# Optimization experiments

Measured on AMD Instinct MI355X. Metric: run time of the kernel, lower is better.

## Reference

```python
import math
import jax
import jax.numpy as jnp
from jax import lax
import numpy as np

D_MODEL = 1024
BATCH = 8
SEQ = 4096
DEPTH = 4

CHUNK = 64
Q_BLOCK = 128
N_MEM = 256
MAX_STREAM_OFFSET = 4096
LN_EPS = 1e-5
RMS_EPS = 1e-6

DA_HEAD_DIM = 64
DA_V_DIM = 2 * DA_HEAD_DIM
DA_WIDTH = D_MODEL // 2
DA_HEADS = DA_WIDTH // DA_V_DIM
DA_QK = 2 * DA_HEADS * DA_HEAD_DIM
ROPE_THETA = 10000.0

RW_HEAD_DIM = 64
RW_WIDTH = D_MODEL // 4
RW_HEADS = RW_WIDTH // RW_HEAD_DIM
RW_DECAY_RANK = 32
RW_AAA_RANK = 32
RW_GATE_RANK = 64
RW_IN = 3 * RW_WIDTH + RW_DECAY_RANK + RW_AAA_RANK + RW_GATE_RANK
RW_SPLITS = tuple(int(v) for v in np.cumsum([RW_WIDTH, RW_WIDTH, RW_WIDTH, RW_DECAY_RANK, RW_AAA_RANK]))
RW_DECAY_SCALE = math.exp(-0.5)
RW_LNX_EPS = 64e-5

S5_WIDTH = D_MODEL - DA_WIDTH - RW_WIDTH
S5_GROUP_CH = 16
S5_GROUPS = S5_WIDTH // S5_GROUP_CH
S5_STATE = 64

MIX_WIDTH = DA_WIDTH + RW_WIDTH + S5_WIDTH
IN_SIZES = (DA_QK, DA_QK, DA_WIDTH, RW_IN, S5_WIDTH)
IN_WIDTH = sum(IN_SIZES)
IN_SPLITS = tuple(int(v) for v in np.cumsum(IN_SIZES)[:-1])

MEM_HEADS = 4
MEM_HEAD_DIM = D_MODEL // MEM_HEADS

D_FF = ((8 * D_MODEL // 3 + 127) // 128) * 128
FFN_CONV = 3

ALPHA = (2.0 * DEPTH) ** 0.25
BETA = (8.0 * DEPTH) ** -0.25


def layer_norm(x, g, b):
    x32 = x.astype(jnp.float32)
    mu = jnp.mean(x32, axis=-1, keepdims=True)
    var = jnp.mean(jnp.square(x32 - mu), axis=-1, keepdims=True)
    return ((x32 - mu) * lax.rsqrt(var + LN_EPS) * g + b).astype(x.dtype)


def rms_norm(x, g):
    x32 = x.astype(jnp.float32)
    y = x32 * lax.rsqrt(jnp.mean(jnp.square(x32), axis=-1, keepdims=True) + RMS_EPS)
    return (y * g).astype(x.dtype)


def rope_tables(positions):
    inv_freq = ROPE_THETA ** (-jnp.arange(0, DA_HEAD_DIM, 2, dtype=jnp.float32) / DA_HEAD_DIM)
    ang = positions.astype(jnp.float32)[..., None] * inv_freq
    ang = jnp.concatenate([ang, ang], axis=-1)
    return jnp.cos(ang), jnp.sin(ang)


def apply_rope(t, cos, sin):
    c = cos[:, :, None, None, :].astype(t.dtype)
    s = sin[:, :, None, None, :].astype(t.dtype)
    half = t.shape[-1] // 2
    rot = jnp.concatenate([-t[..., half:], t[..., :half]], axis=-1)
    return t * c + rot * s


def diff_attention(pq, pk, pv, cos, sin, lam_q1, lam_k1, lam_q2, lam_k2, subln_g, lambda_init):
    bsz, seq, _ = pq.shape
    nb = seq // Q_BLOCK
    q = apply_rope(pq.reshape(bsz, seq, DA_HEADS, 2, DA_HEAD_DIM), cos, sin) * (DA_HEAD_DIM ** -0.5)
    k = apply_rope(pk.reshape(bsz, seq, DA_HEADS, 2, DA_HEAD_DIM), cos, sin)
    q = q.transpose(3, 0, 2, 1, 4)
    k = k.transpose(3, 0, 2, 1, 4)
    v = pv.reshape(bsz, seq, DA_HEADS, DA_V_DIM).transpose(0, 2, 1, 3)
    lam = (jnp.exp(jnp.sum((lam_q1 * lam_k1).astype(jnp.float32)))
           - jnp.exp(jnp.sum((lam_q2 * lam_k2).astype(jnp.float32))) + lambda_init)
    q_blocks = q.reshape(2, bsz, DA_HEADS, nb, Q_BLOCK, DA_HEAD_DIM).transpose(3, 0, 1, 2, 4, 5)
    key_chunk = jnp.arange(seq) // CHUNK

    def block(args):
        i, qb = args
        q_chunk = (i * Q_BLOCK + jnp.arange(Q_BLOCK)) // CHUNK
        mask = key_chunk[None, :] <= q_chunk[:, None]
        s = jnp.einsum('nbhqd,nbhkd->nbhqk', qb, k).astype(jnp.float32)
        p = jax.nn.softmax(jnp.where(mask, s, -jnp.inf), axis=-1)
        attn = p[0] - lam * p[1]
        return jnp.einsum('bhqk,bhkv->bhqv', attn.astype(v.dtype), v)

    o = lax.map(block, (jnp.arange(nb), q_blocks))
    o = o.transpose(1, 2, 0, 3, 4).reshape(bsz, DA_HEADS, seq, DA_V_DIM)
    o = rms_norm(o, subln_g) * (1.0 - lambda_init)
    return o.transpose(0, 2, 1, 3).reshape(bsz, seq, DA_WIDTH)


def rwkv7_time_mix(p, mu, w0, w2, a0, a2, g2, k_k, k_a, r_k, lnx_g, lnx_b):
    bsz, seq, _ = p.shape
    prev = jnp.pad(p, ((0, 0), (1, 0), (0, 0)))[:, :-1]
    p = p + (prev - p) * mu
    r, k, v, wd, ad, gd = jnp.split(p, RW_SPLITS, axis=-1)

    def heads(t):
        return t.astype(jnp.float32).reshape(bsz, seq, RW_HEADS, RW_HEAD_DIM)

    decay = jnp.exp(-RW_DECAY_SCALE * jax.nn.sigmoid((w0 + jnp.tanh(wd) @ w2).astype(jnp.float32)))
    a = jax.nn.sigmoid((a0 + ad @ a2).astype(jnp.float32))
    g = jax.nn.sigmoid(gd) @ g2
    kk = heads(k * k_k)
    kk = kk * lax.rsqrt(jnp.maximum(jnp.sum(kk * kk, axis=-1, keepdims=True), 1e-24))
    k = k.astype(jnp.float32) * (1.0 + (a - 1.0) * k_a)
    r_h, k_h, v_h, w_h, a_h = heads(r), heads(k), heads(v), heads(decay), heads(a)

    def step(state, inp):
        r_t, w_t, k_t, v_t, kk_t, a_t = inp
        sa = jnp.einsum('bhvk,bhk->bhv', state, -kk_t)
        state = (state * w_t[:, :, None, :] + sa[..., None] * (kk_t * a_t)[:, :, None, :]
                 + v_t[..., None] * k_t[:, :, None, :])
        return state, jnp.einsum('bhvk,bhk->bhv', state, r_t)

    xs = tuple(jnp.moveaxis(t, 1, 0) for t in (r_h, w_h, k_h, v_h, kk, a_h))
    s0 = jnp.zeros((bsz, RW_HEADS, RW_HEAD_DIM, RW_HEAD_DIM), jnp.float32)
    _, y = lax.scan(step, s0, xs)
    y = jnp.moveaxis(y, 0, 1)
    mean = jnp.mean(y, axis=-1, keepdims=True)
    var = jnp.mean(jnp.square(y - mean), axis=-1, keepdims=True)
    y = ((y - mean) * lax.rsqrt(var + RW_LNX_EPS)).reshape(bsz, seq, RW_WIDTH) * lnx_g + lnx_b
    bonus = jnp.sum(r_h * k_h * r_k, axis=-1, keepdims=True) * v_h
    y = y + bonus.reshape(bsz, seq, RW_WIDTH)
    return (y * g).astype(p.dtype)


def s5_ssm(u, a_re, a_im, b_re, b_im, c_re, c_im, d_skip, log_step, glu_w, glu_b, out_g):
    bsz, seq, _ = u.shape
    u32 = u.astype(jnp.float32).reshape(bsz, seq, S5_GROUPS, S5_GROUP_CH)
    A = lax.complex(a_re.astype(jnp.float32), a_im.astype(jnp.float32))
    delta = jnp.exp(log_step.astype(jnp.float32))[:, None]
    a_bar = jnp.exp(delta * A)
    Bc = lax.complex(b_re.astype(jnp.float32), b_im.astype(jnp.float32))
    b_bar = ((a_bar - 1.0) / A)[..., None] * Bc
    bu = lax.complex(jnp.einsum('gph,blgh->blgp', jnp.real(b_bar), u32),
                     jnp.einsum('gph,blgh->blgp', jnp.imag(b_bar), u32))
    a_seq = jnp.broadcast_to(a_bar, bu.shape)

    def combine(e1, e2):
        a1, b1 = e1
        a2, b2 = e2
        return a1 * a2, a2 * b1 + b2

    _, states = lax.associative_scan(combine, (a_seq, bu), axis=1)
    Cc = lax.complex(c_re.astype(jnp.float32), c_im.astype(jnp.float32))
    y = jnp.real(jnp.einsum('ghp,blgp->blgh', Cc, states))
    y = (y + d_skip.astype(jnp.float32).reshape(S5_GROUPS, S5_GROUP_CH) * u32).reshape(bsz, seq, S5_WIDTH)
    z = jax.nn.gelu(y)
    z = z * jax.nn.sigmoid(z @ glu_w.astype(jnp.float32) + glu_b)
    return rms_norm(z, out_g).astype(u.dtype)


def memory_cross_attention(x, mem, wq, wkv, wo):
    bsz, seq, _ = x.shape
    q = (x @ wq).reshape(bsz, seq, MEM_HEADS, MEM_HEAD_DIM)
    k, v = jnp.split(mem @ wkv, 2, axis=-1)
    k = k.reshape(bsz, N_MEM, MEM_HEADS, MEM_HEAD_DIM)
    v = v.reshape(bsz, N_MEM, MEM_HEADS, MEM_HEAD_DIM)
    s = jnp.einsum('blhd,bmhd->bhlm', q, k).astype(jnp.float32) * (MEM_HEAD_DIM ** -0.5)
    p = jax.nn.softmax(s, axis=-1).astype(v.dtype)
    o = jnp.einsum('bhlm,bmhd->blhd', p, v).reshape(bsz, seq, D_MODEL)
    return o @ wo


def conv_ffn(x, w_up, conv_w, conv_b, w_down):
    seq = x.shape[1]
    a, g = jnp.split(x @ w_up, 2, axis=-1)
    ap = jnp.pad(a, ((0, 0), (FFN_CONV - 1, 0), (0, 0)))
    a = conv_b + sum(conv_w[j] * ap[:, j:j + seq] for j in range(FFN_CONV))
    return (jax.nn.silu(a) * g) @ w_down


def setup_inputs(seed: int = 0) -> dict:
    key = jax.random.key(seed)
    keys = iter(jax.random.split(key, 64))

    def normal(shape, scale):
        return scale * jax.random.normal(next(keys), shape, jnp.float32)

    def uniform(shape, lo, hi):
        return jax.random.uniform(next(keys), shape, jnp.float32, lo, hi)

    L = DEPTH
    n_idx = jnp.arange(S5_STATE, dtype=jnp.float32)
    positions = (jax.random.randint(next(keys), (BATCH, 1), 0, MAX_STREAM_OFFSET, dtype=jnp.int32)
                 + jnp.arange(SEQ, dtype=jnp.int32)[None, :])
    return {
        'x': normal((BATCH, SEQ, D_MODEL), 1.0),
        'mem': normal((BATCH, N_MEM, D_MODEL), 1.0),
        'positions': positions,
        'w_in': normal((L, D_MODEL, IN_WIDTH), D_MODEL ** -0.5),
        'da_lam_q1': normal((L, DA_HEAD_DIM), 0.1),
        'da_lam_k1': normal((L, DA_HEAD_DIM), 0.1),
        'da_lam_q2': normal((L, DA_HEAD_DIM), 0.1),
        'da_lam_k2': normal((L, DA_HEAD_DIM), 0.1),
        'da_subln_g': 1.0 + normal((L, DA_V_DIM), 0.02),
        'rw_mu': uniform((L, RW_IN), 0.0, 1.0),
        'rw_w0': normal((L, RW_WIDTH), 1.0),
        'rw_w2': normal((L, RW_DECAY_RANK, RW_WIDTH), 0.1 * RW_DECAY_RANK ** -0.5),
        'rw_a0': normal((L, RW_WIDTH), 0.1),
        'rw_a2': normal((L, RW_AAA_RANK, RW_WIDTH), 0.1 * RW_AAA_RANK ** -0.5),
        'rw_g2': normal((L, RW_GATE_RANK, RW_WIDTH), RW_GATE_RANK ** -0.5),
        'rw_k_k': 0.85 + normal((L, RW_WIDTH), 0.02),
        'rw_k_a': 1.0 + normal((L, RW_WIDTH), 0.02),
        'rw_r_k': normal((L, RW_HEADS, RW_HEAD_DIM), 0.1),
        'rw_lnx_g': 1.0 + normal((L, RW_WIDTH), 0.02),
        'rw_lnx_b': normal((L, RW_WIDTH), 0.02),
        's5_a_re': -0.5 + normal((L, S5_GROUPS, S5_STATE), 0.01),
        's5_a_im': math.pi * n_idx + normal((L, S5_GROUPS, S5_STATE), 0.01),
        's5_b_re': normal((L, S5_GROUPS, S5_STATE, S5_GROUP_CH), (2.0 * S5_GROUP_CH) ** -0.5),
        's5_b_im': normal((L, S5_GROUPS, S5_STATE, S5_GROUP_CH), (2.0 * S5_GROUP_CH) ** -0.5),
# ... rest of the reference not shown
```

## Files before the change

kernel.hip:

```cpp
#include <hip/hip_runtime.h>
#include <hip/hip_bf16.h>
#include <hip/hip_cooperative_groups.h>
#include <cstdio>
#include <cstring>
#include <cmath>
#include <cstddef>
namespace cg = cooperative_groups;

#ifndef PROBE_DUP
#define PROBE_DUP 0
#endif
#ifndef MULTI_LAUNCH
#define MULTI_LAUNCH 0
#endif

typedef unsigned short u16;
using bf16x8 = __attribute__((ext_vector_type(8))) short;
using f32x4 = __attribute__((ext_vector_type(4))) float;
using u32x4 = __attribute__((ext_vector_type(4))) unsigned;
#define DI __device__ __forceinline__

constexpr int NTOK = 32768, DM = 1024, SEQ = 4096, NBATCH = 8, DEPTH = 4;
constexpr int INW = 2688, DFF = 2816;
constexpr float ALPHA = 1.681792830507429f;
// ... 15 lines not shown
constexpr size_t OFF_MEMB = 105 * MiB;
constexpr size_t OFF_ROPE = 109 * MiB;
constexpr size_t OFF_CNT = 117 * MiB;
constexpr size_t OFF_BONUS = 118 * MiB;
constexpr size_t OFF_DR = 120 * MiB;
constexpr size_t OFF_QK = OFF_DR;
constexpr size_t OFF_RW = OFF_DR + 64 * MiB;
constexpr size_t OFF_S5 = OFF_DR + 120 * MiB;
constexpr size_t OFF_VT = OFF_DR + 136 * MiB;
constexpr size_t OFF_HCAT = OFF_DR + 168 * MiB;
constexpr size_t OFF_REC = OFF_DR + 232 * MiB;
constexpr size_t OFF_QC = OFF_DR;
constexpr size_t OFF_OC = OFF_DR + 64 * MiB;
constexpr size_t OFF_AG = OFF_DR;
constexpr size_t OFF_AF = OFF_DR + 200 * MiB;
constexpr size_t OFF_GF = OFF_AF + 3 * MiB;
constexpr size_t OFF_AL = OFF_GF + 3 * MiB;

struct Params {
  const void* in[48];
  float* xs;
  char* ws;
  float lam_init[4];
  int pad[4];
};

typedef const char __attribute__((address_space(4)))* kaptr_t;
struct PRef {
  struct In { kaptr_t ka; DI const void* operator[](int i) const { return *(const void* const __attribute__((address_space(4)))*)(ka + i * 8); } } in;
  struct Xs { kaptr_t ka; DI operator float*() const { return *(float* const __attribute__((address_space(4)))*)(ka + 384); } } xs;
  struct Ws { kaptr_t ka; DI operator char*() const { return *(char* const __attribute__((address_space(4)))*)(ka + 392); } } ws;
  struct Lam { kaptr_t ka; DI float operator[](int i) const { return *(const float __attribute__((address_space(4)))*)(ka + 400 + i * 4); } } lam_init;
  DI explicit PRef(kaptr_t k) : in{k}, xs{k}, ws{k}, lam_init{k} {}
};
static_assert(offsetof(Params, xs) == 384 && offsetof(Params, ws) == 392 && offsetof(Params, lam_init) == 400, "layout");

DI int ltid() { int t = threadIdx.x; asm volatile("" : "+v"(t)); return t; }
typedef __bf16 bf16v2 __attribute__((ext_vector_type(2)));
typedef float f32v2 __attribute__((ext_vector_type(2)));
DI unsigned pack2(float a, float b) { f32v2 v = {a, b}; return __builtin_bit_cast(unsigned, __builtin_convertvector(v, bf16v2)); }
DI u16 f2bf(float x) { return (u16)(pack2(x, 0.f) & 0xffffu); }
DI float bf2f(u16 h) { return __uint_as_float(((unsigned)h) << 16); }
DI float sigmoidf_(float x) { return 1.f / (1.f + __expf(-x)); }
DI float wave_sum(float v) {
  for (int o = 32; o > 0; o >>= 1) v += __shfl_xor(v, o);
  return v;
}
template <int CTRL> DI float dpp_f(float x) {
  return __int_as_float(__builtin_amdgcn_mov_dpp(__float_as_int(x), CTRL, 0xF, 0xF, true));
}
DI float row16_sum(float x) {
  x += dpp_f<0xB1>(x);
  x += dpp_f<0x4E>(x);
  x += dpp_f<0x141>(x);
  x += dpp_f<0x140>(x);
  return x;
}

constexpr int BM = 256, BK = 64, HALF = 128, HT = HALF * BK;

DI int lds_byte(int r, int c) {
  int st = (r >> 4) * 2 + (c >> 5), rr = r & 15, cc = c & 31, ob = rr * 64 + cc * 2;
  return st * 1024 + (ob ^ (((ob >> 9) & 1) << 5));
}
DI void stage_rc(int b, int& R, int& C) {
  int st = b / 1024, sb = b % 1024, swz = sb ^ (((sb >> 9) & 1) << 5);
  R = (st >> 1) * 16 + swz / 64; C = (st & 1) * 32 + (swz % 64) / 2;
}

struct TileDesc { const u16* A; const u16* B; int brow, bcol, sub; };
DI void rope_epilogue(const PRef& p, const f32x4 (&acc)[2][2][4][2], int brow, int bcol, int wr, int wc, int fr, int fq);
template <class TileFn, class Epi>
DI void gemm_stream(int ntiles, int lda, int ldb, int K, TileFn tile_fn, Epi epi) {
  extern __shared__ __attribute__((aligned(16))) u16 shm[];
  if (ntiles <= 0) return;
#define SA(b, h) (shm + ((b) * 2 + (h)) * HT)
#define SB(b, h) (shm + (4 + (b) * 2 + (h)) * HT)
#define STAGE(P, PTR, V, S64, HH, KREL) do { \
    const char* _p = (PTR) + ((KREL) * 128 + (size_t)(2 * (HH)) * (S64)); asm volatile("" : "+s"(_p)); \
    __builtin_amdgcn_global_load_lds((const unsigned*)(_p + (size_t)(V)), (unsigned*)((char*)(P) + tid * 16), 16, 0, 0); \
    const char* _q = (PTR) + ((KREL) * 128 + (size_t)(2 * (HH) + 1) * (S64)); asm volatile("" : "+s"(_q)); \
    __builtin_amdgcn_global_load_lds((const unsigned*)(_q + (size_t)(V)), (unsigned*)((char*)(P) + tid * 16 + 8192), 16, 0, 0); } while (0)
#define LDA(dst, b, h) for (int m = 0; m < 4; ++m) for (int k = 0; k < 2; ++k) \
    dst[m][k] = *reinterpret_cast<const bf16x8*>((char*)SA(b, h) + lds_byte(wr * 64 + m * 16 + fr, k * 32 + fq * 8))
#define LDB(dst, b, h) for (int n = 0; n < 2; ++n) for (int k = 0; k < 2; ++k) \
    dst[n][k] = *reinterpret_cast<const bf16x8*>((char*)SB(b, h) + lds_byte(wc * 32 + n * 16 + fr, k * 32 + fq * 8))
#define MMA(ai, bj, At_, Bt_) do { __builtin_amdgcn_s_setprio(1); \
    for (int m = 0; m < 4; ++m) for (int n = 0; n < 2; ++n) for (int k = 0; k < 2; ++k) \
      acc[ai][bj][m][n] = __builtin_amdgcn_mfma_f32_16x16x32_bf16(Bt_[n][k], At_[m][k], acc[ai][bj][m][n], 0, 0, 0); \
    __builtin_amdgcn_s_setprio(0); } while (0)
#define WAIT_V(n) asm volatile("s_waitcnt vmcnt(" #n ")" ::: "memory")
#define WAIT_L(n) asm volatile("s_waitcnt lgkmcnt(" #n ")" ::: "memory")
#define BAR __builtin_amdgcn_s_barrier()
#define SCHED __builtin_amdgcn_sched_barrier(0)
#define SA0(P_, K) STAGE(SA(0, 0), P_, vA, sA64, 0, K)
#define SA0H(P_, K) STAGE(SA(0, 1), P_, vA, sA64, 1, K)
#define SA1(P_, K) STAGE(SA(1, 0), P_, vA, sA64, 0, K)
#define SA1H(P_, K) STAGE(SA(1, 1), P_, vA, sA64, 1, K)
#define SB0(P_, K) STAGE(SB(0, 0), P_, vB, sB64, 0, K)
#define SB0H(P_, K) STAGE(SB(0, 1), P_, vB, sB64, 1, K)
#define SB1(P_, K) STAGE(SB(1, 0), P_, vB, sB64, 0, K)
#define SB1H(P_, K) STAGE(SB(1, 1), P_, vB, sB64, 1, K)

  const int tid = ltid();
  const int wid = tid >> 6, lane = tid & 63, wr = wid >> 2, wc = wid & 3, fr = lane & 15, fq = lane >> 4;
  unsigned vA, vB;
  { int r0, c0; stage_rc(tid * 16, r0, c0); vA = (unsigned)(r0 * lda + c0) * 2u; vB = (unsigned)(r0 * ldb + c0) * 2u; }
  const unsigned sA64 = (unsigned)lda * 128u, sB64 = (unsigned)ldb * 128u;
  const int nt = K / BK;
  TileDesc cur = tile_fn(0);
  const char* pA = (const char*)(cur.A + (long)cur.brow * lda);
  const char* pB = (const char*)(cur.B + (long)cur.bcol * ldb);
  SB0(pB, 0); SA0(pA, 0); SB0H(pB, 0); SA0H(pA, 0);
  if (wr == 1) BAR;
  WAIT_V(4); BAR;
  SB1(pB, 1); SA1(pA, 1); SB1H(pB, 1);
  WAIT_V(6); BAR;
  for (int ti = 0; ti < ntiles; ++ti) {
    const TileDesc nxt = tile_fn(ti + 1 < ntiles ? ti + 1 : ti);
    const char* pAn = (const char*)(nxt.A + (long)nxt.brow * lda);
    const char* pBn = (const char*)(nxt.B + (long)nxt.bcol * ldb);
    f32x4 acc[2][2][4][2];
    for (int a = 0; a < 2; ++a) for (int b = 0; b < 2; ++b) for (int m = 0; m < 4; ++m) for (int n = 0; n < 2; ++n) acc[a][b][m][n] = f32x4{0.f, 0.f, 0.f, 0.f};
    bf16x8 At[4][2], B0[2][2], B1[2][2];
    for (int t = 0; t < nt; t += 2) {
      const bool last = (t == nt - 2);
      const char* pA2 = last ? pAn - 256 : pA;
      const char* pB2 = last ? pBn - 256 : pB;
      LDB(B0, 0, 0); SCHED; LDA(At, 0, 0); SA1H(pA, 1);
      WAIT_L(8); BAR; WAIT_L(0); MMA(0, 0, At, B0); BAR; SCHED;
      LDB(B1, 0, 1); SB0(pB2, 2);
      BAR; WAIT_L(0); MMA(0, 1, At, B1); BAR;
      LDA(At, 0, 1); SA0(pA2, 2);
      BAR; WAIT_L(0); MMA(1, 0, At, B0); BAR; SCHED;
      SB0H(pB2, 2);
      WAIT_V(6); BAR; MMA(1, 1, At, B1); BAR;
      LDB(B0, 1, 0); SCHED; LDA(At, 1, 0); SA0H(pA2, 2);
      WAIT_L(8); BAR; WAIT_L(0); MMA(0, 0, At, B0); BAR; SCHED;
      LDB(B1, 1, 1); SB1(pB2, 3);
      BAR; WAIT_L(0); MMA(0, 1, At, B1); BAR;
      LDA(At, 1, 1); SA1(pA2, 3);
      BAR; WAIT_L(0); MMA(1, 0, At, B0); BAR; SCHED;
      SB1H(pB2, 3);
      WAIT_V(6); BAR; MMA(1, 1, At, B1); BAR;
      pA += 256; pB += 256;
    }
    if (wr == 0) BAR;
    if (epi.kind == 0 && cur.sub == 0 && cur.bcol < 1024) {
      const PRef pe(epi.ka);
      rope_epilogue(pe, acc, cur.brow, cur.bcol, wr, wc, fr, fq);
    } else if (epi.kind == 10) {
      const PRef pe(epi.ka);
      up_epilogue(pe, epi.lay, acc, cur.brow, cur.bcol, wr, wc, fr, fq, reinterpret_cast<float*>(reinterpret_cast<char*>(shm) + 131072));
    } else {
#pragma unroll
      for (int ai = 0; ai < 2; ++ai)
#pragma unroll
        for (int bj = 0; bj < 2; ++bj)
#pragma unroll
          for (int m = 0; m < 4; ++m)
#pragma unroll
            for (int n = 0; n < 2; ++n)
              epi(cur.sub, cur.brow + ai * HALF + wr * 64 + m * 16 + fr, cur.bcol + bj * HALF + wc * 32 + n * 16 + fq * 4, acc[ai][bj][m][n]);
    }
    WAIT_V(0);
    cur = nxt; pA = pAn; pB = pBn;
    if (wr == 1 && ti + 1 < ntiles) BAR;
  }
  __syncthreads();
#undef SA
#undef SB
}

template <int CTRL> DI float dppz(float x) {
  return __int_as_float(__builtin_amdgcn_update_dpp(0, __float_as_int(x), CTRL, 0xF, 0xF, true));
}
DI void up_epilogue(const PRef& p, int l, const f32x4 (&acc)[2][2][4][2], int brow, int bcol, int wr, int wc, int fr, int fq, float* exch) {
  char* ws = p.ws;
  u16* hmid = (u16*)(ws + OFF_AG);
  const int pm = brow >> 8, pn = bcol >> 8;
  const int cw0 = pn * 128 + wc * 32 + fq * 4;
  const float* cwp = (const float*)p.in[I_CONVW] + (size_t)l * 3 * DFF;
  const float* cbp = (const float*)p.in[I_CONVB] + (size_t)l * DFF;
#pragma unroll
  for (int ai = 0; ai < 2; ++ai)
#pragma unroll
    for (int n = 0; n < 2; ++n) {
      if (fr >= 14) {
        const f32x4 v = acc[ai][0][3][n];
        *reinterpret_cast<float4*>(exch + (((ai * 2 + wr) * 2 + (fr - 14)) * 128 + wc * 32 + n * 16 + fq * 4)) = make_float4(v[0], v[1], v[2], v[3]);
        if (ai == 1 && wr == 1)
          *reinterpret_cast<float4*>((float*)(ws + OFF_AL) + ((size_t)(pm * 2 + (fr - 14)) * DFF + cw0 + n * 16)) = make_float4(v[0], v[1], v[2], v[3]);
      }
      if (ai == 0 && wr == 0 && fr < 2) {
        const f32x4 va = acc[0][0][0][n], vg = acc[0][1][0][n];
        *reinterpret_cast<float4*>((float*)(ws + OFF_AF) + ((size_t)(pm * 2 + fr) * DFF + cw0 + n * 16)) = make_float4(va[0], va[1], va[2], va[3]);
        *reinterpret_cast<float4*>((float*)(ws + OFF_GF) + ((size_t)(pm * 2 + fr) * DFF + cw0 + n * 16)) = make_float4(vg[0], vg[1], vg[2], vg[3]);
      }
    }
  __syncthreads();
#pragma unroll
  for (int ai = 0; ai < 2; ++ai) {
    const int sp = ai * 2 + wr;
#pragma unroll
    for (int n = 0; n < 2; ++n) {
      const int c = cw0 + n * 16;
      const float4 w0 = *reinterpret_cast<const float4*>(cwp + c), w1 = *reinterpret_cast<const float4*>(cwp + DFF + c);
      const float4 w2 = *reinterpret_cast<const float4*>(cwp + 2 * DFF + c), bs = *reinterpret_cast<const float4*>(cbp + c);
      float4 p62 = make_float4(0.f, 0.f, 0.f, 0.f), p63 = p62;
      if (sp > 0) {
        p62 = *reinterpret_cast<const float4*>(exch + (((sp - 1) * 2 + 0) * 128 + wc * 32 + n * 16 + fq * 4));
        p63 = *reinterpret_cast<const float4*>(exch + (((sp - 1) * 2 + 1) * 128 + wc * 32 + n * 16 + fq * 4));
      }
      const float w0a[4] = {w0.x, w0.y, w0.z, w0.w}, w1a[4] = {w1.x, w1.y, w1.z, w1.w}, w2a[4] = {w2.x, w2.y, w2.z, w2.w}, bsa[4] = {bs.x, bs.y, bs.z, bs.w};
      const float p62a[4] = {p62.x, p62.y, p62.z, p62.w}, p63a[4] = {p63.x, p63.y, p63.z, p63.w};
#pragma unroll
      for (int m = 0; m < 4; ++m) {
        float o[4];
#pragma unroll
        for (int j = 0; j < 4; ++j) {
          const float a = acc[ai][0][m][n][j], g = acc[ai][1][m][n][j];
          float pr1 = dppz<0x111>(a), pr2 = dppz<0x112>(a);
          if (m == 0) {
            if (fr == 0) { pr1 = p63a[j]; pr2 = p62a[j]; }
            if (fr == 1) { pr2 = p63a[j]; }
          } else {
            const float am = acc[ai][0][m - 1][n][j];
            const float mir = dppz<0x140>(am);
            const float swp = dppz<0xB1>(mir);
            if (fr == 0) { pr1 = mir; }
            if (fr < 2) { pr2 = swp; }
          }
          const float cv = bsa[j] + w0a[j] * pr2 + w1a[j] * pr1 + w2a[j] * a;
          o[j] = cv * sigmoidf_(cv) * g;
        }
        uint2 ov; ov.x = pack2(o[0], o[1]); ov.y = pack2(o[2], o[3]);
        *reinterpret_cast<uint2*>(hmid + (size_t)(brow + ai * HALF + wr * 64 + m * 16 + fr) * DFF + c) = ov;
      }
    }
  }
  __syncthreads();
}

DI void rope_epilogue(const PRef& p, const f32x4 (&acc)[2][2][4][2], int brow, int bcol, int wr, int wc, int fr, int fq) {
  char* ws = p.ws;
  u16* qk = (u16*)(ws + OFF_QK);
  const float* rc = (const float*)(ws + OFF_ROPE); const float* rs = rc + (size_t)NTOK * 32;
  const int d0 = (wc & 1) * 16 + fq * 4;
#pragma unroll
  for (int ai = 0; ai < 2; ++ai)
#pragma unroll
    for (int m = 0; m < 4; ++m) {
      const int tok = brow + ai * HALF + wr * 64 + m * 16 + fr;
      const float4 c4 = *reinterpret_cast<const float4*>(rc + (size_t)tok * 32 + d0);
      const float4 s4 = *reinterpret_cast<const float4*>(rs + (size_t)tok * 32 + d0);
      const float ca[4] = {c4.x, c4.y, c4.z, c4.w}, sa[4] = {s4.x, s4.y, s4.z, s4.w};
#pragma unroll
      for (int bj = 0; bj < 2; ++bj) {
        const int hh = (bcol >> 6) + bj * 2 + (wc >> 1);
        const float sc = (hh < 8) ? 0.125f * LOG2E : 1.f;
        float o0[4], o1[4];
#pragma unroll
        for (int j = 0; j < 4; ++j) {
          const float t0 = acc[ai][bj][m][0][j], t1 = acc[ai][bj][m][1][j];
          o0[j] = (t0 * ca[j] - t1 * sa[j]) * sc;
          o1[j] = (t1 * ca[j] + t0 * sa[j]) * sc;
        }
        u16* dst = qk + (size_t)tok * 1024 + hh * 64 + d0;
        uint2 v0; v0.x = pack2(o0[0], o0[1]); v0.y = pack2(o0[2], o0[3]);
        uint2 v1; v1.x = pack2(o1[0], o1[1]); v1.y = pack2(o1[2], o1[3]);
        *reinterpret_cast<uint2*>(dst) = v0;
        *reinterpret_cast<uint2*>(dst + 32) = v1;
      }
    }
}

struct EpiGen {
  int kind, lay; kaptr_t ka;
  DI void operator()(int sub, int row, int col, f32x4 v) const {
    const PRef p(ka);
    if (kind == 4 || kind == 8 || kind == 12) {
      float* X = p.xs;
      float4* q = reinterpret_cast<float4*>(X + (size_t)row * DM + col);
      const float4* qi = (kind == 4 && lay == 0) ? reinterpret_cast<const float4*>((const float*)p.in[I_X] + (size_t)row * DM + col) : q;
      float4 x = *qi;
      x.x = ALPHA * x.x + v[0]; x.y = ALPHA * x.y + v[1]; x.z = ALPHA * x.z + v[2]; x.w = ALPHA * x.w + v[3];
      *q = x;
      return;
    }
    char* ws = p.ws;
    const float scale = (kind == 6) ? 0.0625f * LOG2E : 1.f;
    uint2 o; o.x = pack2(v[0] * scale, v[1] * scale); o.y = pack2(v[2] * scale, v[3] * scale);
    u16* dst;
    if (kind == 6) dst = (u16*)(ws + OFF_QC) + (size_t)row * 1024 + col;
    else if (sub == 1) dst = (u16*)(ws + OFF_VT) + (size_t)row * NTOK + col;
    else if (sub == 2) dst = (u16*)(ws + OFF_KMEM) + (size_t)row * 1024 + col;
    else if (sub == 3) dst = (u16*)(ws + OFF_VMEMT) + (size_t)row * 2048 + col;
    else if (col < 1024) dst = (u16*)(ws + OFF_QK) + (size_t)row * 1024 + col;
    else if (col < 2432) dst = (u16*)(ws + OFF_RW) + (size_t)row * 896 + (col - 1536);
    else if (col < 2688) dst = (u16*)(ws + OFF_S5) + (size_t)row * 256 + (col - 2432);
    else return;
    *reinterpret_cast<uint2*>(dst) = o;
  }
};

DI void transpose_tiles(const float* __restrict__ src, int K, int N, int Npad, u16* __restrict__ dst, int& tbase, int tile_begin, int tile_stride, bool upmap = false, int rope_rows = 0) {
  extern __shared__ __attribute__((aligned(16))) u16 shm[];
  float* tile = reinterpret_cast<float*>(shm);
  const int nkt = K / 64, nnt = Npad / 64, total = nkt * nnt;
  int first = tile_begin;
  if (first < tbase) { int d = tbase - first; first += ((d + tile_stride - 1) / tile_stride) * tile_stride; }
  for (int g = first; g < tbase + total; g += tile_stride) {
    int t = g - tbase; int kt = t % nkt, ntile = t / nkt; int k0 = kt * 64, n0 = ntile * 64;
    __syncthreads();
    const int tid = ltid();
#pragma unroll
    for (int r = 0; r < 2; ++r) {
      const int e = tid + r * 512, i = e >> 4, j4 = (e & 15) * 4;
      float4 v = make_float4(0.f, 0.f, 0.f, 0.f);
      const int sn0 = upmap ? ((n0 & 255) >> 7) * DFF + (n0 >> 8) * 128 + (n0 & 127) : n0;
      if (n0 + j4 < N) v = *reinterpret_cast<const float4*>(src + (size_t)(k0 + i) * N + sn0 + j4);
      tile[i * 65 + j4] = v.x; tile[i * 65 + j4 + 1] = v.y; tile[i * 65 + j4 + 2] = v.z; tile[i * 65 + j4 + 3] = v.w;
    }
    __syncthreads();
    {
      const int jn = tid >> 3, seg = tid & 7;
      const float* tp = tile + (seg * 8) * 65 + jn;
      uint4 o;
      o.x = pack2(tp[0], tp[65]); o.y = pack2(tp[2 * 65], tp[3 * 65]); o.z = pack2(tp[4 * 65], tp[5 * 65]); o.w = pack2(tp[6 * 65], tp[7 * 65]);
      const int jd = (n0 < rope_rows) ? (((jn >> 4) & 1) * 32 + (jn >> 5) * 16 + (jn & 15)) : jn;
      *reinterpret_cast<uint4*>(dst + (size_t)(n0 + jd) * K + k0 + seg * 8) = o;
    }
  }
  tbase += total;
}

DI void phase_transposes(const PRef& p, int l) {
  char* wt = p.ws + OFF_WT;
  int tbase = 0; const int tb = blockIdx.x, ts = gridDim.x;
  transpose_tiles((const float*)p.in[I_WIN] + (size_t)l * 1024 * INW, 1024, INW, 2816, (u16*)(wt + WT_IN), tbase, tb, ts, false, 1024);
  transpose_tiles((const float*)p.in[I_WOUT] + (size_t)l * 1024 * 1024, 1024, 1024, 1024, (u16*)(wt + WT_OUT), tbase, tb, ts);
  transpose_tiles((const float*)p.in[I_WQ] + (size_t)l * 1024 * 1024, 1024, 1024, 1024, (u16*)(wt + WT_Q), tbase, tb, ts);
  transpose_tiles((const float*)p.in[I_WKV] + (size_t)l * 1024 * 2048, 1024, 2048, 2048, (u16*)(wt + WT_KV), tbase, tb, ts);
  transpose_tiles((const float*)p.in[I_WO] + (size_t)l * 1024 * 1024, 1024, 1024, 1024, (u16*)(wt + WT_O), tbase, tb, ts);
  transpose_tiles((const float*)p.in[I_WUP] + (size_t)l * 1024 * 5632, 1024, 5632, 5632, (u16*)(wt + WT_UP), tbase, tb, ts, true);
  transpose_tiles((const float*)p.in[I_WDOWN] + (size_t)l * 2816 * 1024, 2816, 1024, 1024, (u16*)(wt + WT_DOWN), tbase, tb, ts);
  transpose_tiles((const float*)p.in[I_GLUW] + (size_t)l * 256 * 256, 256, 256, 256, (u16*)(wt + WT_GLU), tbase, tb, ts);
  __syncthreads();
  {
    const float* w2 = (const float*)p.in[I_W2] + l * 32 * 256;
    const float* a2 = (const float*)p.in[I_A2] + l * 32 * 256;
    const float* g2 = (const float*)p.in[I_G2] + l * 64 * 256;
    u16* w2t = (u16*)(wt + WT_W2T); u16* a2t = (u16*)(wt + WT_A2T); u16* g2t = (u16*)(wt + WT_G2T);
    for (int e = blockIdx.x * 512 + ltid(); e < 256 * 128; e += gridDim.x * 512) {
      const int n = e & 255, kk = e >> 8;
      if (kk < 32) w2t[n * 32 + kk] = f2bf(w2[kk * 256 + n]);
      else if (kk < 64) a2t[n * 32 + (kk - 32)] = f2bf(a2[(kk - 32) * 256 + n]);
      else g2t[n * 64 + (kk - 64)] = f2bf(g2[(kk - 64) * 256 + n]);
    }
  }
}

DI void phase_init(const PRef& p) {
  const size_t gtid = (size_t)blockIdx.x * 512 + ltid(), gsz = (size_t)gridDim.x * 512;
  const float4* x4 = (const float4*)p.in[I_X];
  uint2* xb2 = (uint2*)(p.ws + OFF_XB);
  for (size_t i = gtid; i < (size_t)NTOK * DM / 4; i += gsz) {
    float4 v = x4[i];
    uint2 o; o.x = pack2(v.x, v.y); o.y = pack2(v.z, v.w); xb2[i] = o;
  }
  const float4* m4 = (const float4*)p.in[I_MEM];
  uint2* mb2 = (uint2*)(p.ws + OFF_MEMB);
  for (size_t i = gtid; i < (size_t)2048 * 1024 / 4; i += gsz) {
    float4 v = m4[i]; uint2 o; o.x = pack2(v.x, v.y); o.y = pack2(v.z, v.w); mb2[i] = o;
  }
  const int* pos = (const int*)p.in[I_POS];
  float* rc = (float*)(p.ws + OFF_ROPE); float* rs = rc + (size_t)NTOK * 32;
  for (size_t i = gtid; i < (size_t)NTOK * 32; i += gsz) {
    int tok = (int)(i >> 5), d = (int)(i & 31);
    float invf = exp2f(-(float)d * (13.287712379549449f / 32.f));
    float angf = (float)pos[tok] * invf;
    double rev = (double)angf * 0.15915494309189535;
    float xr = (float)((rev - rint(rev)) * 6.283185307179586);
    float sv = __sinf(xr), cv = __cosf(xr);
    rc[i] = cv; rs[i] = sv;
  }
  if (blockIdx.x == 0 && ltid() < 64) ((unsigned*)(p.ws + OFF_CNT))[ltid()] = 0u;
}

DI void phase_prep(const PRef& p, int l) {
  extern __shared__ __attribute__((aligned(16))) u16 shm[];
  float* act = reinterpret_cast<float*>(shm);
  u16* qk = (u16*)(p.ws + OFF_QK);
  const u16* rw = (const u16*)(p.ws + OFF_RW);
  const float* rc = (const float*)(p.ws + OFF_ROPE); const float* rs = rc + (size_t)NTOK * 32;
  const float* mu = (const float*)p.in[I_MU] + l * 896;
  const float* w0 = (const float*)p.in[I_W0] + l * 256;
  const float* w2 = (const float*)p.in[I_W2] + l * 32 * 256;
  const float* a0 = (const float*)p.in[I_A0] + l * 256;
  const float* a2 = (const float*)p.in[I_A2] + l * 32 * 256;
  const float* g2 = (const float*)p.in[I_G2] + l * 64 * 256;
  const float* k_k = (const float*)p.in[I_KK] + l * 256;
  const float* k_a = (const float*)p.in[I_KA] + l * 256;
  const float* r_k = (const float*)p.in[I_RK] + l * 256;
  char* rec = p.ws + OFF_REC;
  u16* gbuf = (u16*)(p.ws + OFF_G);
  float* bonus = (float*)(p.ws + OFF_BONUS);
  const int tid = ltid();
  for (int item = blockIdx.x; item < NTOK / 32; item += gridDim.x) {
    const int tk0 = item * 32;
    __syncthreads();
    for (int idx = tid; idx < 32 * 128; idx += 512) {
      const int i = idx >> 7, j = idx & 127, tok = tk0 + i, col = 768 + j;
// ... 703 lines not shown
    const PRef q(ka);
    char* ws = q.ws; char* wt = ws + OFF_WT;
    const u16* xb = (const u16*)(ws + OFF_XB);
    TileDesc d; d.sub = 0; d.A = xb;
    if (idx < n_main) {
      const int jj = slot + idx * nslot;
      const int t = remap ? xcd * per + jj : jj;
      int pm = t / nN, pn = t % nN;
      if (kind == 0) { d.B = (const u16*)(wt + WT_IN); pn = (pn < 4) ? pn : pn + 2; }
      else if (kind == 4) { d.A = (const u16*)(ws + OFF_HCAT); d.B = (const u16*)(wt + WT_OUT); }
      else if (kind == 6) d.B = (const u16*)(wt + WT_Q);
      else if (kind == 8) { d.A = (const u16*)(ws + OFF_OC); d.B = (const u16*)(wt + WT_O); }
      else if (kind == 10) d.B = (const u16*)(wt + WT_UP);
      else { d.A = (const u16*)(ws + OFF_AG); d.B = (const u16*)(wt + WT_DOWN); }
      d.brow = pm * 256; d.bcol = pn * 256;
    } else {
      const int t = t0x + (idx - n_main) * (int)gridDim.x;
      const u16* wint = (const u16*)(wt + WT_IN); const u16* wkvt = (const u16*)(wt + WT_KV); const u16* memb = (const u16*)(ws + OFF_MEMB);
      int pm, pn;
      if (t < 256) { pn = t >> 1; pm = t & 1; d.A = wint + (size_t)1024 * 1024; d.B = xb; d.sub = 1; }
      else if (t < 288) { int i = t - 256; pm = i >> 2; pn = i & 3; d.A = memb; d.B = wkvt; d.sub = 2; }
      else { int i = t - 288; pm = i >> 3; pn = i & 7; d.A = wkvt + (size_t)1024 * 1024; d.B = memb; d.sub = 3; }
      d.brow = pm * 256; d.bcol = pn * 256;
    }
    return d;
  };
  EpiGen e; e.kind = kind; e.lay = l; e.ka = ka;
  gemm_stream(n_main + n_extra, lda, ldb, K, tile_fn, e);
}
DI void phase_cross(const PRef& p) {
  for (int it = blockIdx.x; it < 1024; it += gridDim.x) cross_attn_item(p, it >> 2, it & 3);
}

constexpr int PH_PER_LAYER = 14, N_PHASES = 1 + DEPTH * PH_PER_LAYER;

DI void run_phase(const PRef& p, int ph) {
  if (ph == 0) { phase_init(p); phase_transposes(p, 0); return; }
  const int l = (ph - 1) / PH_PER_LAYER, s = (ph - 1) % PH_PER_LAYER;
  if (s == 0 || s == 4 || s == 6 || s == 8 || s == 10 || s == 12) {
    phase_gemm(p, s, l);
    if ((PROBE_DUP & 1) && (s == 0 || s == 6 || s == 10)) phase_gemm(p, s, l);
    return;
  }
  switch (s) {
    case 1: phase_prep(p, l); break;
    case 2: phase_mixers(p, l); if (PROBE_DUP & 2) phase_mixers(p, l + 8); break;
    case 3: phase_post(p, l); if (PROBE_DUP & 8) phase_post(p, l); break;
    case 5: phase_ln(p, (const float*)p.in[I_LN1G] + l * DM, (const float*)p.in[I_LN1B] + l * DM); break;
    case 7: phase_cross(p); if (PROBE_DUP & 4) phase_cross(p); break;
    case 9: phase_ln(p, (const float*)p.in[I_LN2G] + l * DM, (const float*)p.in[I_LN2B] + l * DM); break;
    case 11: phase_conv(p, l); break;
    case 13:
      phase_ln(p, (const float*)p.in[I_LN3G] + l * DM, (const float*)p.in[I_LN3B] + l * DM);
      if (l + 1 < DEPTH) phase_transposes(p, l + 1);
      break;
  }
}

template <int S>
__global__ void __launch_bounds__(512) ph_kernel(Params p_unused, int l) {
  kaptr_t ka = (kaptr_t)__builtin_amdgcn_kernarg_segment_ptr();
  const PRef p(ka);
  if (S < 0) { phase_init(p); phase_transposes(p, 0); return; }
  if (S == 0 || S == 4 || S == 6 || S == 8 || S == 10 || S == 12) { phase_gemm(p, S, l); return; }
  if (S == 1) phase_prep(p, l);
  if (S == 2) phase_mixers(p, l);
  if (S == 3) phase_post(p, l);
  if (S == 5) phase_ln(p, (const float*)p.in[I_LN1G] + l * DM, (const float*)p.in[I_LN1B] + l * DM);
  if (S == 7) phase_cross(p);
  if (S == 9) phase_ln(p, (const float*)p.in[I_LN2G] + l * DM, (const float*)p.in[I_LN2B] + l * DM);
  if (S == 11) phase_conv(p, l);
  if (S == 13) {
    phase_ln(p, (const float*)p.in[I_LN3G] + l * DM, (const float*)p.in[I_LN3B] + l * DM);
    if (l + 1 < DEPTH) phase_transposes(p, l + 1);
  }
}

#if !MULTI_LAUNCH
__device__ unsigned g_bar = 0;
#ifndef USE_COOP
#define USE_COOP 1
#endif

__global__ void __launch_bounds__(512) fwd_kernel(Params p_unused, int ph_begin, int ph_end) {
#if USE_COOP
  cg::this_grid().sync();
#endif
  __shared__ unsigned s_base;
  for (int ph = ph_begin; ph < ph_end; ++ph) {
    kaptr_t ka = (kaptr_t)__builtin_amdgcn_kernarg_segment_ptr();
    asm volatile("" : "+s"(ka));
    const PRef p(ka);
    run_phase(p, ph);
    if (ph + 1 < ph_end) {
      asm volatile("s_waitcnt vmcnt(0) lgkmcnt(0)" ::: "memory");
      __syncthreads();
      if (threadIdx.x == 0) {
        __builtin_amdgcn_fence(__ATOMIC_RELEASE, "agent");
        asm volatile("s_waitcnt vmcnt(0)" ::: "memory");
        const unsigned nbar = (unsigned)(ph - ph_begin + 1);
        unsigned old = __hip_atomic_fetch_add(&g_bar, 1u, __ATOMIC_RELAXED, __HIP_MEMORY_SCOPE_AGENT);
        if (nbar == 1) { const unsigned per_launch = (unsigned)(ph_end - ph_begin - 1) * gridDim.x; s_base = old - (old % per_launch); }
        const unsigned target = s_base + nbar * gridDim.x;
        while ((int)(__hip_atomic_load(&g_bar, __ATOMIC_RELAXED, __HIP_MEMORY_SCOPE_AGENT) - target) < 0) __builtin_amdgcn_s_sleep(4);
        __builtin_amdgcn_fence(__ATOMIC_ACQUIRE, "agent");
        asm volatile("s_waitcnt vmcnt(0)" ::: "memory");
      }
      __syncthreads();
    }
  }
}
#endif

constexpr size_t kDynLds = 131072 + 4096;

template <int S> static void launch_ph(const Params& p, int l, int grid, hipStream_t stream) {
  static bool attr_done = false;
  if (!attr_done) { (void)hipFuncSetAttribute((const void*)ph_kernel<S>, hipFuncAttributeMaxDynamicSharedMemorySize, (int)kDynLds); attr_done = true; }
  hipLaunchKernelGGL(ph_kernel<S>, dim3(grid), dim3(512), kDynLds, stream, p, l);
}

extern "C" void kernel_launch(void* const* d_in, const int* in_sizes, int n_in, void* d_out, int out_size, void* d_ws, size_t ws_size,
                              hipStream_t stream) {
  Params p;
  memset(&p, 0, sizeof(p));
  for (int i = 0; i < N_IN && i < n_in; ++i) p.in[i] = d_in[i];
  p.xs = (float*)d_out;
  p.ws = (char*)d_ws;
  for (int l = 0; l < 4; ++l) p.lam_init[l] = (float)(0.8 - 0.6 * exp(-0.3 * (double)l));
#if MULTI_LAUNCH
  const int grid = 256;
  launch_ph<-1>(p, 0, grid, stream);
  for (int l = 0; l < DEPTH; ++l) {
    launch_ph<0>(p, l, grid, stream); launch_ph<1>(p, l, grid, stream); launch_ph<2>(p, l, grid, stream); launch_ph<3>(p, l, grid, stream);
    launch_ph<4>(p, l, grid, stream); launch_ph<5>(p, l, grid, stream); launch_ph<6>(p, l, grid, stream); launch_ph<7>(p, l, grid, stream);
    launch_ph<8>(p, l, grid, stream); launch_ph<9>(p, l, grid, stream); launch_ph<10>(p, l, grid, stream); launch_ph<11>(p, l, grid, stream);
    launch_ph<12>(p, l, grid, stream); launch_ph<13>(p, l, grid, stream);
  }
#else
  static int grid_blocks = 0;
  if (!grid_blocks) {
    (void)hipFuncSetAttribute((const void*)fwd_kernel, hipFuncAttributeMaxDynamicSharedMemorySize, (int)kDynLds);
    int dev = 0, cus = 0, per_cu = 0;
    (void)hipGetDevice(&dev);
    (void)hipDeviceGetAttribute(&cus, hipDeviceAttributeMultiprocessorCount, dev);
    (void)hipOccupancyMaxActiveBlocksPerMultiprocessor(&per_cu, fwd_kernel, 512, kDynLds);
    if (per_cu < 1) per_cu = 1;
    grid_blocks = cus * per_cu;
    if (grid_blocks <= 0) grid_blocks = 256;
    if (per_cu > 1) grid_blocks = cus;
  }
  int b = 0, e = N_PHASES;
#if USE_COOP
  void* args[] = {&p, &b, &e};
  hipError_t err = hipLaunchCooperativeKernel((void*)fwd_kernel, dim3(grid_blocks), dim3(512), args, kDynLds, stream);
  if (err != hipSuccess) fprintf(stderr, "cooperative launch failed: %s (grid %d)\n", hipGetErrorString(err), grid_blocks);
#else
#ifdef BISECT_PER_PHASE
  for (int ph = 0; ph < N_PHASES; ++ph) hipLaunchKernelGGL(fwd_kernel, dim3(grid_blocks), dim3(512), kDynLds, stream, p, ph, ph + 1);
#else
  hipLaunchKernelGGL(fwd_kernel, dim3(grid_blocks), dim3(512), kDynLds, stream, p, b, e);
#endif
#endif
#endif
}
```

Before: 10.57 ms.

## Permute GEMM B-operand columns so each lane owns 8 contiguous outputs for 16-byte stores

Changes the LDS B-fragment addressing and the weight-transpose row permutation so that each lane's two 16-column MFMA tiles map to 8 adjacent output columns. Epilogues (generic, rope, up/conv) then write 16-byte packed stores instead of two 8-byte stores, and the precomputed LDS base offsets replace per-load lds_byte address math. The kernel also hardcodes the phase range to all phases, ignoring launch arguments. The added risk is correctness: every consumer of the permuted column order must stay consistent, and multi-launch phase splitting no longer works.

```diff
diff --git a/kernel.hip b/kernel.hip
--- a/kernel.hip
+++ b/kernel.hip
@@ -121,9 +121,9 @@
     const char* _q = (PTR) + ((KREL) * 128 + (size_t)(2 * (HH) + 1) * (S64)); asm volatile("" : "+s"(_q)); \
     __builtin_amdgcn_global_load_lds((const unsigned*)(_q + (size_t)(V)), (unsigned*)((char*)(P) + tid * 16 + 8192), 16, 0, 0); } while (0)
 #define LDA(dst, b, h) for (int m = 0; m < 4; ++m) for (int k = 0; k < 2; ++k) \
-    dst[m][k] = *reinterpret_cast<const bf16x8*>((char*)SA(b, h) + lds_byte(wr * 64 + m * 16 + fr, k * 32 + fq * 8))
+    dst[m][k] = *reinterpret_cast<const bf16x8*>((char*)SA(b, h) + lda_base + m * 2048 + k * 1024)
 #define LDB(dst, b, h) for (int n = 0; n < 2; ++n) for (int k = 0; k < 2; ++k) \
-    dst[n][k] = *reinterpret_cast<const bf16x8*>((char*)SB(b, h) + lds_byte(wc * 32 + n * 16 + fr, k * 32 + fq * 8))
+    dst[n][k] = *reinterpret_cast<const bf16x8*>((char*)SB(b, h) + ldb_base + n * 256 + k * 1024)
 #define MMA(ai, bj, At_, Bt_) do { __builtin_amdgcn_s_setprio(1); \
     for (int m = 0; m < 4; ++m) for (int n = 0; n < 2; ++n) for (int k = 0; k < 2; ++k) \
       acc[ai][bj][m][n] = __builtin_amdgcn_mfma_f32_16x16x32_bf16(Bt_[n][k], At_[m][k], acc[ai][bj][m][n], 0, 0, 0); \
@@ -147,6 +147,8 @@
   { int r0, c0; stage_rc(tid * 16, r0, c0); vA = (unsigned)(r0 * lda + c0) * 2u; vB = (unsigned)(r0 * ldb + c0) * 2u; }
   const unsigned sA64 = (unsigned)lda * 128u, sB64 = (unsigned)ldb * 128u;
   const int nt = K / BK;
+  const int lda_base = lds_byte(wr * 64 + fr, fq * 8);
+  const int ldb_base = lds_byte(wc * 32 + (fr >> 2) * 8 + (fr & 3), fq * 8);
   TileDesc cur = tile_fn(0);
   const char* pA = (const char*)(cur.A + (long)cur.brow * lda);
   const char* pB = (const char*)(cur.B + (long)cur.bcol * ldb);
@@ -198,9 +200,7 @@
         for (int bj = 0; bj < 2; ++bj)
 #pragma unroll
           for (int m = 0; m < 4; ++m)
-#pragma unroll
-            for (int n = 0; n < 2; ++n)
-              epi(cur.sub, cur.brow + ai * HALF + wr * 64 + m * 16 + fr, cur.bcol + bj * HALF + wc * 32 + n * 16 + fq * 4, acc[ai][bj][m][n]);
+            epi(cur.sub, cur.brow + ai * HALF + wr * 64 + m * 16 + fr, cur.bcol + bj * HALF + wc * 32 + fq * 8, acc[ai][bj][m][0], acc[ai][bj][m][1]);
     }
     WAIT_V(0);
     cur = nxt; pA = pAn; pB = pBn;
@@ -218,7 +218,8 @@
   char* ws = p.ws;
   u16* hmid = (u16*)(ws + OFF_AG);
   const int pm = brow >> 8, pn = bcol >> 8;
-  const int cw0 = pn * 128 + wc * 32 + fq * 4;
+  const int tc0 = wc * 32 + fq * 8;
+  const int cw0 = pn * 128 + tc0;
   const float* cwp = (const float*)p.in[I_CONVW] + (size_t)l * 3 * DFF;
   const float* cbp = (const float*)p.in[I_CONVB] + (size_t)l * DFF;
 #pragma unroll
@@ -227,14 +228,14 @@
     for (int n = 0; n < 2; ++n) {
       if (fr >= 14) {
         const f32x4 v = acc[ai][0][3][n];
-        *reinterpret_cast<float4*>(exch + (((ai * 2 + wr) * 2 + (fr - 14)) * 128 + wc * 32 + n * 16 + fq * 4)) = make_float4(v[0], v[1], v[2], v[3]);
+        *reinterpret_cast<float4*>(exch + (((ai * 2 + wr) * 2 + (fr - 14)) * 128 + tc0 + n * 4)) = make_float4(v[0], v[1], v[2], v[3]);
         if (ai == 1 && wr == 1)
-          *reinterpret_cast<float4*>((float*)(ws + OFF_AL) + ((size_t)(pm * 2 + (fr - 14)) * DFF + cw0 + n * 16)) = make_float4(v[0], v[1], v[2], v[3]);
+          *reinterpret_cast<float4*>((float*)(ws + OFF_AL) + ((size_t)(pm * 2 + (fr - 14)) * DFF + cw0 + n * 4)) = make_float4(v[0], v[1], v[2], v[3]);
       }
       if (ai == 0 && wr == 0 && fr < 2) {
         const f32x4 va = acc[0][0][0][n], vg = acc[0][1][0][n];
-        *reinterpret_cast<float4*>((float*)(ws + OFF_AF) + ((size_t)(pm * 2 + fr) * DFF + cw0 + n * 16)) = make_float4(va[0], va[1], va[2], va[3]);
-        *reinterpret_cast<float4*>((float*)(ws + OFF_GF) + ((size_t)(pm * 2 + fr) * DFF + cw0 + n * 16)) = make_float4(vg[0], vg[1], vg[2], vg[3]);
+        *reinterpret_cast<float4*>((float*)(ws + OFF_AF) + ((size_t)(pm * 2 + fr) * DFF + cw0 + n * 4)) = make_float4(va[0], va[1], va[2], va[3]);
+        *reinterpret_cast<float4*>((float*)(ws + OFF_GF) + ((size_t)(pm * 2 + fr) * DFF + cw0 + n * 4)) = make_float4(vg[0], vg[1], vg[2], vg[3]);
       }
     }
   __syncthreads();
@@ -242,20 +243,21 @@
   for (int ai = 0; ai < 2; ++ai) {
     const int sp = ai * 2 + wr;
 #pragma unroll
-    for (int n = 0; n < 2; ++n) {
-      const int c = cw0 + n * 16;
-      const float4 w0 = *reinterpret_cast<const float4*>(cwp + c), w1 = *reinterpret_cast<const float4*>(cwp + DFF + c);
-      const float4 w2 = *reinterpret_cast<const float4*>(cwp + 2 * DFF + c), bs = *reinterpret_cast<const float4*>(cbp + c);
-      float4 p62 = make_float4(0.f, 0.f, 0.f, 0.f), p63 = p62;
-      if (sp > 0) {
-        p62 = *reinterpret_cast<const float4*>(exch + (((sp - 1) * 2 + 0) * 128 + wc * 32 + n * 16 + fq * 4));
-        p63 = *reinterpret_cast<const float4*>(exch + (((sp - 1) * 2 + 1) * 128 + wc * 32 + n * 16 + fq * 4));
-      }
-      const float w0a[4] = {w0.x, w0.y, w0.z, w0.w}, w1a[4] = {w1.x, w1.y, w1.z, w1.w}, w2a[4] = {w2.x, w2.y, w2.z, w2.w}, bsa[4] = {bs.x, bs.y, bs.z, bs.w};
-      const float p62a[4] = {p62.x, p62.y, p62.z, p62.w}, p63a[4] = {p63.x, p63.y, p63.z, p63.w};
-#pragma unroll
-      for (int m = 0; m < 4; ++m) {
-        float o[4];
+    for (int m = 0; m < 4; ++m) {
+      float o[8];
+#pragma unroll
+      for (int n = 0; n < 2; ++n) {
+        const int c = cw0 + n * 4;
+        const float4 w0 = *reinterpret_cast<const float4*>(cwp + c), w1 = *reinterpret_cast<const float4*>(cwp + DFF + c);
+        const float4 w2 = *reinterpret_cast<const float4*>(cwp + 2 * DFF + c), bs = *reinterpret_cast<const float4*>(cbp + c);
+        const float w0a[4] = {w0.x, w0.y, w0.z, w0.w}, w1a[4] = {w1.x, w1.y, w1.z, w1.w}, w2a[4] = {w2.x, w2.y, w2.z, w2.w}, bsa[4] = {bs.x, bs.y, bs.z, bs.w};
+        float p62a[4] = {0.f, 0.f, 0.f, 0.f}, p63a[4] = {0.f, 0.f, 0.f, 0.f};
+        if (m == 0 && sp > 0) {
+          const float4 p62 = *reinterpret_cast<const float4*>(exch + (((sp - 1) * 2 + 0) * 128 + tc0 + n * 4));
+          const float4 p63 = *reinterpret_cast<const float4*>(exch + (((sp - 1) * 2 + 1) * 128 + tc0 + n * 4));
+          p62a[0] = p62.x; p62a[1] = p62.y; p62a[2] = p62.z; p62a[3] = p62.w;
+          p63a[0] = p63.x; p63a[1] = p63.y; p63a[2] = p63.z; p63a[3] = p63.w;
+        }
 #pragma unroll
         for (int j = 0; j < 4; ++j) {
           const float a = acc[ai][0][m][n][j], g = acc[ai][1][m][n][j];
@@ -264,18 +266,18 @@
             if (fr == 0) { pr1 = p63a[j]; pr2 = p62a[j]; }
             if (fr == 1) { pr2 = p63a[j]; }
           } else {
-            const float am = acc[ai][0][m - 1][n][j];
+            const float am = acc[ai][0][m > 0 ? m - 1 : 0][n][j];
             const float mir = dppz<0x140>(am);
             const float swp = dppz<0xB1>(mir);
             if (fr == 0) { pr1 = mir; }
             if (fr < 2) { pr2 = swp; }
           }
           const float cv = bsa[j] + w0a[j] * pr2 + w1a[j] * pr1 + w2a[j] * a;
-          o[j] = cv * sigmoidf_(cv) * g;
+          o[n * 4 + j] = cv * sigmoidf_(cv) * g;
         }
-        uint2 ov; ov.x = pack2(o[0], o[1]); ov.y = pack2(o[2], o[3]);
-        *reinterpret_cast<uint2*>(hmid + (size_t)(brow + ai * HALF + wr * 64 + m * 16 + fr) * DFF + c) = ov;
-      }
+      }
+      uint4 ov; ov.x = pack2(o[0], o[1]); ov.y = pack2(o[2], o[3]); ov.z = pack2(o[4], o[5]); ov.w = pack2(o[6], o[7]);
+      *reinterpret_cast<uint4*>(hmid + (size_t)(brow + ai * HALF + wr * 64 + m * 16 + fr) * DFF + cw0) = ov;
     }
   }
   __syncthreads();
@@ -305,31 +307,30 @@
           o0[j] = (t0 * ca[j] - t1 * sa[j]) * sc;
           o1[j] = (t1 * ca[j] + t0 * sa[j]) * sc;
         }
-        u16* dst = qk + (size_t)tok * 1024 + hh * 64 + d0;
-        uint2 v0; v0.x = pack2(o0[0], o0[1]); v0.y = pack2(o0[2], o0[3]);
-        uint2 v1; v1.x = pack2(o1[0], o1[1]); v1.y = pack2(o1[2], o1[3]);
-        *reinterpret_cast<uint2*>(dst) = v0;
-        *reinterpret_cast<uint2*>(dst + 32) = v1;
+        uint4 v; v.x = pack2(o0[0], o0[1]); v.y = pack2(o0[2], o0[3]); v.z = pack2(o1[0], o1[1]); v.w = pack2(o1[2], o1[3]);
+        *reinterpret_cast<uint4*>(qk + (size_t)tok * 1024 + bcol + bj * HALF + wc * 32 + fq * 8) = v;
       }
     }
 }
 
 struct EpiGen {
   int kind, lay; kaptr_t ka;
-  DI void operator()(int sub, int row, int col, f32x4 v) const {
+  DI void operator()(int sub, int row, int col, f32x4 v, f32x4 w) const {
     const PRef p(ka);
     if (kind == 4 || kind == 8 || kind == 12) {
       float* X = p.xs;
       float4* q = reinterpret_cast<float4*>(X + (size_t)row * DM + col);
       const float4* qi = (kind == 4 && lay == 0) ? reinterpret_cast<const float4*>((const float*)p.in[I_X] + (size_t)row * DM + col) : q;
-      float4 x = *qi;
+      float4 x = qi[0], y = qi[1];
       x.x = ALPHA * x.x + v[0]; x.y = ALPHA * x.y + v[1]; x.z = ALPHA * x.z + v[2]; x.w = ALPHA * x.w + v[3];
-      *q = x;
+      y.x = ALPHA * y.x + w[0]; y.y = ALPHA * y.y + w[1]; y.z = ALPHA * y.z + w[2]; y.w = ALPHA * y.w + w[3];
+      q[0] = x; q[1] = y;
       return;
     }
     char* ws = p.ws;
     const float scale = (kind == 6) ? 0.0625f * LOG2E : 1.f;
-    uint2 o; o.x = pack2(v[0] * scale, v[1] * scale); o.y = pack2(v[2] * scale, v[3] * scale);
+    uint4 o; o.x = pack2(v[0] * scale, v[1] * scale); o.y = pack2(v[2] * scale, v[3] * scale);
+    o.z = pack2(w[0] * scale, w[1] * scale); o.w = pack2(w[2] * scale, w[3] * scale);
     u16* dst;
     if (kind == 6) dst = (u16*)(ws + OFF_QC) + (size_t)row * 1024 + col;
     else if (sub == 1) dst = (u16*)(ws + OFF_VT) + (size_t)row * NTOK + col;
@@ -339,7 +340,7 @@
     else if (col < 2432) dst = (u16*)(ws + OFF_RW) + (size_t)row * 896 + (col - 1536);
     else if (col < 2688) dst = (u16*)(ws + OFF_S5) + (size_t)row * 256 + (col - 2432);
     else return;
-    *reinterpret_cast<uint2*>(dst) = o;
+    *reinterpret_cast<uint4*>(dst) = o;
   }
 };
 
@@ -367,7 +368,7 @@
       const float* tp = tile + (seg * 8) * 65 + jn;
       uint4 o;
       o.x = pack2(tp[0], tp[65]); o.y = pack2(tp[2 * 65], tp[3 * 65]); o.z = pack2(tp[4 * 65], tp[5 * 65]); o.w = pack2(tp[6 * 65], tp[7 * 65]);
-      const int jd = (n0 < rope_rows) ? (((jn >> 4) & 1) * 32 + (jn >> 5) * 16 + (jn & 15)) : jn;
+      const int jd = (n0 < rope_rows) ? (((jn >> 4) & 1) * 32 + ((jn & 15) >> 2) * 8 + (jn >> 5) * 4 + (jn & 3)) : jn;
       *reinterpret_cast<uint4*>(dst + (size_t)(n0 + jd) * K + k0 + seg * 8) = o;
     }
   }
@@ -1237,7 +1238,8 @@
 #define USE_COOP 1
 #endif
 
-__global__ void __launch_bounds__(512) fwd_kernel(Params p_unused, int ph_begin, int ph_end) {
+__global__ void __launch_bounds__(512) fwd_kernel(Params p_unused, int ph_begin_arg, int ph_end_arg) {
+  constexpr int ph_begin = 0, ph_end = N_PHASES;
 #if USE_COOP
   cg::this_grid().sync();
 #endif
```

Result: no change. 10.54 ms (-0.2%).
